# Kernel optimization log

Measured on AMD Instinct MI355X. Metric: run time of the kernel, lower is better.

Reference implementation:

```python
import math
import jax
import jax.numpy as jnp
from jax import lax

D_MODEL = 1024
BATCH = 16
SEQ = 2048
DEPTH = 4
DEC_BATCH = 2
DEC_SEQ = 8192

ATTN_HEADS = 8
ATTN_KV_HEADS = 2
HEAD_DIM = 64
ATTN_Q_WIDTH = ATTN_HEADS * HEAD_DIM
ATTN_KV_WIDTH = ATTN_KV_HEADS * HEAD_DIM
WINDOW = 128
ATTN_BLOCK = 128
NUM_BUCKETS = 32
MAX_DISTANCE = 128

GMLP_WIDTH = 512
GMLP_GROUPS = 4
GMLP_CHUNK = 128

SSD_INNER = 1024
SSD_HEAD_DIM = 64
SSD_HEADS = SSD_INNER // SSD_HEAD_DIM
SSD_GROUPS = 2
SSD_STATE = 128
SSD_CONV = 3
SSD_CHUNK = 128
SSD_XBC = SSD_INNER + 2 * SSD_GROUPS * SSD_STATE
N_DIR = 2

N_BRANCH = 3
FF_DIM = 4 * D_MODEL
EPS = 1e-6
NEG_INF = -1e30

IN_WIDTHS = (ATTN_Q_WIDTH, ATTN_KV_WIDTH, ATTN_KV_WIDTH, GMLP_WIDTH, GMLP_WIDTH,
             SSD_INNER, SSD_XBC, N_DIR * SSD_HEADS, N_BRANCH * D_MODEL)
IN_PROJ = sum(IN_WIDTHS)


def _split_points(widths):
    pts, acc = [], 0
    for w in widths[:-1]:
        acc += w
        pts.append(acc)
    return pts


def rms_f32(x, g):
    xf = x.astype(jnp.float32)
    return xf * lax.rsqrt(jnp.mean(xf * xf, axis=-1, keepdims=True) + EPS) * g.astype(jnp.float32)


def rms_norm(x, g):
    return rms_f32(x, g).astype(x.dtype)


def t5_bucket(rel):
    nb = NUM_BUCKETS // 2
    max_exact = nb // 2
    ret = jnp.where(rel > 0, nb, 0)
    n = jnp.abs(rel)
    n_safe = jnp.maximum(n, 1).astype(jnp.float32)
    large = max_exact + (jnp.log(n_safe / max_exact) / math.log(MAX_DISTANCE / max_exact)
                         * (nb - max_exact)).astype(jnp.int32)
    large = jnp.minimum(large, nb - 1)
    return ret + jnp.where(n < max_exact, n, large)


def window_attention(q, k, v, q_g, k_g, sink, rel_bias):
    b, s, _ = q.shape
    nb = s // ATTN_BLOCK
    grp = ATTN_HEADS // ATTN_KV_HEADS
    blk = ATTN_BLOCK
    qn = rms_f32(q.reshape(b, s, ATTN_HEADS, HEAD_DIM), q_g) * (HEAD_DIM ** -0.5)
    qn = qn.reshape(b, nb, blk, ATTN_KV_HEADS, grp, HEAD_DIM)
    kn = rms_f32(k.reshape(b, s, ATTN_KV_HEADS, HEAD_DIM), k_g)
    vv = v.reshape(b, s, ATTN_KV_HEADS, HEAD_DIM).astype(jnp.float32)

    def windows(t):
        tp = jnp.pad(t, ((0, 0), (blk, blk), (0, 0), (0, 0)))
        tb = tp.reshape(b, nb + 2, blk, ATTN_KV_HEADS, HEAD_DIM)
        return jnp.concatenate([tb[:, :-2], tb[:, 1:-1], tb[:, 2:]], axis=2)

    kw = windows(kn)
    vw = windows(vv)
    scores = jnp.einsum('bnqhgd,bnkhd->bnhgqk', qn, kw)
    qi = jnp.arange(blk)[:, None]
    ki = jnp.arange(3 * blk)[None, :]
    rel = ki - blk - qi
    bias = rel_bias[t5_bucket(rel)].astype(jnp.float32)
    bias = bias.transpose(2, 0, 1).reshape(ATTN_KV_HEADS, grp, blk, 3 * blk)
    key_pos = jnp.arange(nb)[:, None] * blk - blk + ki
    mask = (jnp.abs(rel) <= WINDOW)[None] & ((key_pos >= 0) & (key_pos < s))[:, None, :]
    scores = jnp.where(mask[None, :, None, None], scores + bias, NEG_INF)
    snk = sink.astype(jnp.float32).reshape(ATTN_KV_HEADS, grp)[None, None, :, :, None, None]
    m = jnp.maximum(jnp.max(scores, axis=-1, keepdims=True), snk)
    pr = jnp.exp(scores - m)
    denom = jnp.sum(pr, axis=-1, keepdims=True) + jnp.exp(snk - m)
    out = jnp.einsum('bnhgqk,bnkhd->bnqhgd', pr / denom, vw)
    return out.reshape(b, s, ATTN_Q_WIDTH)


def spatial_gating(u, v, ln_g, ln_b, w_s, b_s):
    b, s, _ = u.shape
    u = jax.nn.gelu(u)
    vf = jax.nn.gelu(v).astype(jnp.float32)
    mu = jnp.mean(vf, axis=-1, keepdims=True)
    var = jnp.mean(jnp.square(vf - mu), axis=-1, keepdims=True)
    vn = ((vf - mu) * lax.rsqrt(var + EPS) * ln_g.astype(jnp.float32) + ln_b.astype(jnp.float32)).astype(u.dtype)
    vn = vn.reshape(b, s // GMLP_CHUNK, GMLP_CHUNK, GMLP_GROUPS, GMLP_WIDTH // GMLP_GROUPS)
    sv = jnp.einsum('gts,bcsge->bctge', w_s, vn) + b_s.T[:, :, None]
    return u * sv.reshape(b, s, GMLP_WIDTH)


def ssd_chunked(x, dt, a, bm, cm):
    b, s, h, p = x.shape
    g = bm.shape[2]
    j = h // g
    nc = s // SSD_CHUNK
    L = SSD_CHUNK
    xdt = (x.astype(jnp.float32) * dt[..., None]).reshape(b, nc, L, g, j, p)
    acum = jnp.cumsum((dt * a).reshape(b, nc, L, g, j), axis=2)
    bc = bm.reshape(b, nc, L, g, SSD_STATE)
    cc = cm.reshape(b, nc, L, g, SSD_STATE)
    seg = acum[:, :, :, None] - acum[:, :, None, :]
    tri = jnp.tril(jnp.ones((L, L), dtype=bool))
    decay = jnp.exp(jnp.where(tri[:, :, None, None], seg, -jnp.inf))
    cb = jnp.einsum('bclgn,bcsgn->bclsg', cc, bc)
    y_diag = jnp.einsum('bclsg,bclsgj,bcsgjp->bclgjp', cb, decay, xdt)
    decay_to_end = jnp.exp(acum[:, :, -1:] - acum)
    states = jnp.einsum('bclgn,bclgj,bclgjp->bcgjpn', bc, decay_to_end, xdt)
    chunk_decay = jnp.exp(acum[:, :, -1])

    def step(carry, inp):
        st, dec = inp
        return carry * dec[..., None, None] + st, carry

    init = jnp.zeros((b, g, j, p, SSD_STATE), dtype=states.dtype)
    _, prev = lax.scan(step, init, (jnp.swapaxes(states, 0, 1), jnp.swapaxes(chunk_decay, 0, 1)))
    prev = jnp.swapaxes(prev, 0, 1)
    y_off = jnp.einsum('bclgn,bcgjpn,bclgj->bclgjp', cc, prev, jnp.exp(acum))
    return (y_diag + y_off).reshape(b, s, h, p)


def ssd_branch(z, xbc, dt_raw, conv_w, conv_b, dt_bias, a_log, d_skip, norm_g):
    b, s, _ = xbc.shape
    pad = SSD_CONV // 2
    xp = jnp.pad(xbc, ((0, 0), (pad, pad), (0, 0)))
    conv = conv_b + xp[:, 0:s] * conv_w[0]
    for i in range(1, SSD_CONV):
        conv = conv + xp[:, i:i + s] * conv_w[i]
    xbc = jax.nn.silu(conv)
    xs, bm, cm = jnp.split(xbc, [SSD_INNER, SSD_INNER + SSD_GROUPS * SSD_STATE], axis=-1)
    xs = xs.reshape(b, s, SSD_HEADS, SSD_HEAD_DIM)
    bm = bm.reshape(b, s, SSD_GROUPS, SSD_STATE)
    cm = cm.reshape(b, s, SSD_GROUPS, SSD_STATE)
    dt = jax.nn.softplus(dt_raw.astype(jnp.float32).reshape(b, s, N_DIR, SSD_HEADS) + dt_bias.astype(jnp.float32))
    a = -jnp.exp(a_log.astype(jnp.float32))
    y_fwd = ssd_chunked(xs, dt[:, :, 0], a[0], bm, cm)
    flip = lambda t: jnp.flip(t, axis=1)
    y_bwd = flip(ssd_chunked(flip(xs), flip(dt[:, :, 1]), a[1], flip(bm), flip(cm)))
    y = y_fwd + y_bwd + d_skip.astype(jnp.float32)[:, None] * xs.astype(jnp.float32)
    y = y.reshape(b, s, SSD_INNER) * jax.nn.silu(z.astype(jnp.float32))
    yn = rms_f32(y.reshape(b, s, SSD_GROUPS, SSD_INNER // SSD_GROUPS), norm_g.reshape(SSD_GROUPS, -1))
    return yn.reshape(b, s, SSD_INNER).astype(z.dtype)


def encoder_layer(x, rel_bias, p):
    b, s, _ = x.shape
    xn = rms_norm(x, p['norm_mix_g'])
    proj = xn @ p['w_in']
    q, k, v, gu, gv, z, xbc, dt_raw, gates = jnp.split(proj, _split_points(IN_WIDTHS), axis=-1)
    y_a = window_attention(q, k, v, p['q_norm_g'], p['k_norm_g'], p['attn_sink'], rel_bias).astype(x.dtype)
    y_b = spatial_gating(gu, gv, p['gmlp_ln_g'], p['gmlp_ln_b'], p['w_spatial'], p['b_spatial'])
    y_c = ssd_branch(z, xbc, dt_raw, p['conv_w'], p['conv_b'], p['dt_bias'], p['a_log'], p['d_skip'], p['ssd_norm_g'])
    gt = jax.nn.sigmoid(gates.astype(jnp.float32)).astype(x.dtype).reshape(b, s, N_BRANCH, D_MODEL)
    merged = (gt[:, :, 0] * (y_a @ p['w_up_attn'])
              + gt[:, :, 1] * (y_b @ p['w_up_gmlp'])
              + gt[:, :, 2] * (y_c @ p['w_up_ssd']))
    h = x + merged @ p['w_out']
    hn = rms_norm(h, p['norm_ff_g'])
    ff = jnp.square(jax.nn.relu(hn @ p['w_ff1'])) @ p['w_ff2']
    return h + ff


def setup_inputs(seed: int = 0) -> dict:
    key = jax.random.key(seed)
    ks = jax.random.split(key, 32)
    f32 = jnp.float32

    def nrm(k, shape, scale):
        return jax.random.normal(k, shape, f32) * scale

    def gain(k, shape):
        return 1.0 + 0.05 * jax.random.normal(k, shape, f32)

    dt0 = jnp.exp(jax.random.uniform(ks[15], (DEPTH, N_DIR, SSD_HEADS), f32, math.log(1e-3), math.log(1e-1)))
    return {
        'x_prompt': nrm(ks[0], (BATCH, SEQ, D_MODEL), 1.0),
        'x_sample': nrm(ks[1], (DEC_BATCH, DEC_SEQ, D_MODEL), 1.0),
        'rel_bias': nrm(ks[2], (NUM_BUCKETS, ATTN_HEADS), 0.5),
        'norm_mix_g': gain(ks[3], (DEPTH, D_MODEL)),
        'w_in': nrm(ks[4], (DEPTH, D_MODEL, IN_PROJ), D_MODEL ** -0.5),
        'q_norm_g': gain(ks[5], (DEPTH, HEAD_DIM)),
        'k_norm_g': gain(ks[6], (DEPTH, HEAD_DIM)),
        'attn_sink': nrm(ks[7], (DEPTH, ATTN_HEADS), 1.0),
        'gmlp_ln_g': gain(ks[8], (DEPTH, GMLP_WIDTH)),
        'gmlp_ln_b': nrm(ks[9], (DEPTH, GMLP_WIDTH), 0.02),
        'w_spatial': nrm(ks[10], (DEPTH, GMLP_GROUPS, GMLP_CHUNK, GMLP_CHUNK), GMLP_CHUNK ** -0.5),
        'b_spatial': gain(ks[11], (DEPTH, GMLP_GROUPS, GMLP_CHUNK)),
        'conv_w': nrm(ks[12], (DEPTH, SSD_CONV, SSD_XBC), SSD_CONV ** -0.5),
        'conv_b': nrm(ks[13], (DEPTH, SSD_XBC), 0.02),
        'dt_bias': dt0 + jnp.log(-jnp.expm1(-dt0)),
        'a_log': jnp.log(jax.random.uniform(ks[14], (DEPTH, N_DIR, SSD_HEADS), f32, 1.0, 16.0)),
        'd_skip': gain(ks[16], (DEPTH, SSD_HEADS)),
        'ssd_norm_g': gain(ks[17], (DEPTH, SSD_INNER)),
        'w_up_attn': nrm(ks[18], (DEPTH, ATTN_Q_WIDTH, D_MODEL), ATTN_Q_WIDTH ** -0.5),
        'w_up_gmlp': nrm(ks[19], (DEPTH, GMLP_WIDTH, D_MODEL), GMLP_WIDTH ** -0.5),
        'w_up_ssd': nrm(ks[20], (DEPTH, SSD_INNER, D_MODEL), SSD_INNER ** -0.5),
        'w_out': nrm(ks[21], (DEPTH, D_MODEL, D_MODEL), D_MODEL ** -0.5),
        'norm_ff_g': gain(ks[22], (DEPTH, D_MODEL)),
        'w_ff1': nrm(ks[23], (DEPTH, D_MODEL, FF_DIM), D_MODEL ** -0.5),
        'w_ff2': nrm(ks[24], (DEPTH, FF_DIM, D_MODEL), FF_DIM ** -0.5),
    }


def reference(x_prompt, x_sample, rel_bias, norm_mix_g, w_in, q_norm_g, k_norm_g, attn_sink,
              gmlp_ln_g, gmlp_ln_b, w_spatial, b_spatial, conv_w, conv_b, dt_bias, a_log, d_skip,
              ssd_norm_g, w_up_attn, w_up_gmlp, w_up_ssd, w_out, norm_ff_g, w_ff1, w_ff2):
    y_prompt = x_prompt
    y_sample = x_sample
    for l in range(DEPTH):
        p = {
            'norm_mix_g': norm_mix_g[l], 'w_in': w_in[l],
            'q_norm_g': q_norm_g[l], 'k_norm_g': k_norm_g[l], 'attn_sink': attn_sink[l],
            'gmlp_ln_g': gmlp_ln_g[l], 'gmlp_ln_b': gmlp_ln_b[l],
            'w_spatial': w_spatial[l], 'b_spatial': b_spatial[l],
            'conv_w': conv_w[l], 'conv_b': conv_b[l], 'dt_bias': dt_bias[l], 'a_log': a_log[l],
            'd_skip': d_skip[l], 'ssd_norm_g': ssd_norm_g[l],
# ... rest of the reference not shown
```

## Files before the change

kernel.hip:

```cpp
#include <hip/hip_runtime.h>
#include <hip/hip_fp16.h>
#include <hip/hip_cooperative_groups.h>
#include <type_traits>
namespace cg = cooperative_groups;

#ifndef MULTI_LAUNCH
#define MULTI_LAUNCH 0
#endif

typedef _Float16 h16;
using h16x8 = __attribute__((ext_vector_type(8))) _Float16;
using h16x4 = __attribute__((ext_vector_type(4))) _Float16;
using h16x2 = __attribute__((ext_vector_type(2))) _Float16;
using f32x4 = __attribute__((ext_vector_type(4))) float;

constexpr int LDP = 7456, TG = 16384, NLAYER = 4, LDH = 4160;
constexpr int CQ = 0, CK = 512, CV = 640, CGU = 768, CGV = 1280, CZ = 1792, CX = 2816, CDT = 4352, CG = 4384;
constexpr float EPS = 1e-6f;
constexpr long O_WIN = 0, O_UPA = 7456L * 1024, O_UPB = O_UPA + 524288, O_UPC = O_UPB + 524288, O_WOUT = O_UPC + 1048576,
               O_FF1 = O_WOUT + 1048576, O_FF2 = O_FF1 + 4194304, O_WSP = O_FF2 + 1024L * LDH, WL = O_WSP + 65536;
constexpr int SHM_GEMM = 131072, SHM_TOTAL = 163840, SHM_TAB = 162816;
constexpr int NSTEPS = 1 + 3 * 32;

#define PFIELDS(X)                                                                                                         \
  X(0, const float*, x_prompt) X(1, const float*, x_sample) X(2, const float*, rel_bias) X(3, const float*, norm_mix_g)    \
  X(4, const float*, w_in) X(5, const float*, q_norm_g) X(6, const float*, k_norm_g) X(7, const float*, attn_sink)         \
  X(8, const float*, gmlp_ln_g) X(9, const float*, gmlp_ln_b) X(10, const float*, w_spatial) X(11, const float*, b_spatial) \
  X(12, const float*, conv_w) X(13, const float*, conv_b) X(14, const float*, dt_bias) X(15, const float*, a_log)          \
  X(16, const float*, d_skip) X(17, const float*, ssd_norm_g) X(18, const float*, w_up_attn) X(19, const float*, w_up_gmlp) \
  X(20, const float*, w_up_ssd) X(21, const float*, w_out) X(22, const float*, norm_ff_g) X(23, const float*, w_ff1)       \
  X(24, const float*, w_ff2) X(25, float*, out) X(26, h16*, wt) X(27, h16*, proj) X(28, h16*, bufA) X(29, h16*, bufB)      \
  X(30, h16*, st) X(31, float*, rssX) X(32, float*, rssH) X(33, float*, dtbuf) X(34, float*, dec) X(35, float*, ssq) X(36, unsigned*, bar)
struct Params {
#define X(i, T, n) T n;
  PFIELDS(X)
#undef X
  int step_lo, step_hi;
};

__device__ __forceinline__ float wave_sum(float v) {
#pragma unroll
  for (int o = 32; o > 0; o >>= 1) v += __shfl_xor(v, o, 64);
  return v;
}
__device__ __forceinline__ float gelu_t(float x) {
  float u2 = 1.5957691216057308f * (x + 0.044715f * x * x * x);
  return x * __builtin_amdgcn_rcpf(1.f + __expf(-u2));
}
__device__ __forceinline__ float silu_f(float x) { return x * __builtin_amdgcn_rcpf(1.f + __expf(-x)); }
__device__ __forceinline__ float clampf(float x, float lo, float hi) { return fminf(fmaxf(x, lo), hi); }

__device__ __forceinline__ int opaque_tid() { int t = threadIdx.x; asm volatile("" : "+v"(t)); return t; }
__device__ __forceinline__ int opaque_bid() { int b = blockIdx.x; asm volatile("" : "+s"(b)); return b; }
#define CTX const int TIDX = opaque_tid(); const int BIDX = opaque_bid(); (void)TIDX; (void)BIDX

__device__ void prep_tile(const float* __restrict__ src, int K, int N, h16* __restrict__ dst, const float* __restrict__ scale,
                          int nt, int kt, char* shm, int ldd = 0) {
  CTX;
  float(*tile)[65] = (float(*)[65])shm;
  const int tid = TIDX;
  const int n0 = nt * 64, k0 = kt * 64;
  {
    int nn = tid & 63, kk0 = tid >> 6;
#pragma unroll
    for (int i = 0; i < 8; ++i) {
      int kk = kk0 + 8 * i;
      float v = 0.f;
      if (n0 + nn < N) {
        v = src[(size_t)(k0 + kk) * N + n0 + nn];
        if (scale) v *= scale[k0 + kk];
      }
      tile[kk][nn] = v;
    }
  }
  __syncthreads();
  {
    int kk = tid & 63, nn0 = tid >> 6;
#pragma unroll
    for (int i = 0; i < 8; ++i) {
      int nn = nn0 + 8 * i;
      if (n0 + nn < N) dst[(size_t)(n0 + nn) * (ldd ? ldd : K) + k0 + kk] = (h16)tile[kk][nn];
    }
  }
  __syncthreads();
}

__device__ void phase_prep(const Params& p, char* shm) {
  CTX;
  constexpr int T_IN = 117 * 16, T_UA = 16 * 8, T_UC = 16 * 16, T_F = 64 * 16, T_SP = 16;
  constexpr int PER = T_IN + 2 * T_UA + 2 * T_UC + 2 * T_F + T_SP;
  for (int item = BIDX; item < PER * NLAYER; item += gridDim.x) {
    int l = item / PER, r = item % PER;
    h16* wl = p.wt + (size_t)l * WL;
    if (r < T_IN) { prep_tile(p.w_in + (size_t)l * 1024 * LDP, 1024, LDP, wl + O_WIN, p.norm_mix_g + l * 1024, r / 16, r % 16, shm); continue; }
    r -= T_IN;
    if (r < T_UA) { prep_tile(p.w_up_attn + (size_t)l * 512 * 1024, 512, 1024, wl + O_UPA, nullptr, r / 8, r % 8, shm); continue; }
    r -= T_UA;
    if (r < T_UA) { prep_tile(p.w_up_gmlp + (size_t)l * 512 * 1024, 512, 1024, wl + O_UPB, nullptr, r / 8, r % 8, shm); continue; }
    r -= T_UA;
    if (r < T_UC) { int hf = r >> 7, rr = r & 127; prep_tile(p.w_up_ssd + (size_t)l * 1024 * 1024 + (size_t)hf * 512 * 1024, 512, 1024, wl + O_UPC + hf * 524288, p.ssd_norm_g + l * 1024 + hf * 512, rr / 8, rr % 8, shm); continue; }
    r -= T_UC;
    if (r < T_UC) { prep_tile(p.w_out + (size_t)l * 1024 * 1024, 1024, 1024, wl + O_WOUT, nullptr, r / 16, r % 16, shm); continue; }
    r -= T_UC;
    if (r < T_F) { prep_tile(p.w_ff1 + (size_t)l * 1024 * 4096, 1024, 4096, wl + O_FF1, p.norm_ff_g + l * 1024, r / 16, r % 16, shm); continue; }
    r -= T_F;
    if (r < T_F) { prep_tile(p.w_ff2 + (size_t)l * 4096 * 1024, 4096, 1024, wl + O_FF2, nullptr, r / 64, r % 64, shm, LDH); continue; }
    r -= T_F;
    {
      const float* s = p.w_spatial + (size_t)l * 65536 + r * 4096;
      h16* d = wl + O_WSP + r * 4096;
      for (int i = TIDX; i < 4096; i += 512) d[i] = (h16)s[i];
    }
  }
}

__device__ void phase_pre(const Params& p, int g) {
  CTX;
  const float* xin = (g < 2) ? p.x_prompt + (size_t)g * TG * 1024 : p.x_sample;
  float* xo = p.out + (size_t)g * TG * 1024;
  const int wid = TIDX >> 6, lane = TIDX & 63;
  for (int row = BIDX * 8 + wid; row < TG; row += gridDim.x * 8) {
    const float4* s4 = (const float4*)(xin + (size_t)row * 1024);
    float4* d4 = (float4*)(xo + (size_t)row * 1024);
    float ss = 0.f;
#pragma unroll
    for (int i = 0; i < 4; ++i) {
      int idx = i * 64 + lane;
      float4 v = s4[idx];
      d4[idx] = v;
      ss += v.x * v.x + v.y * v.y + v.z * v.z + v.w * v.w;
      h16x4 hv = {(h16)v.x, (h16)v.y, (h16)v.z, (h16)v.w};
      *(h16x4*)(p.bufA + (size_t)row * 1024 + idx * 4) = hv;
    }
    ss = wave_sum(ss);
    if (lane == 0) p.rssX[row] = ss;
  }
}

#define LAS __attribute__((address_space(3)))
constexpr int BK = 64, HALF = 128, HTB = HALF * BK * 2;
__device__ __forceinline__ int lds_byte(int r, int c) {
  const int st = (r >> 4) * 2 + (c >> 5), rr = r & 15, cc = c & 31, ob = rr * 64 + cc * 2;
  return st * 1024 + (ob ^ (((ob >> 9) & 1) << 5));
}
__device__ __forceinline__ void stage_rc(int b, int& R, int& C) {
  const int st = b / 1024, sb = b % 1024, swz = sb ^ (((sb >> 9) & 1) << 5);
  R = (st >> 1) * 16 + swz / 64;
  C = (st & 1) * 32 + (swz % 64) / 2;
}
__device__ __forceinline__ int perm32(int rho) { const int n = rho >> 4, i = rho & 15; return 8 * (i >> 2) + 4 * n + (i & 3); }

struct Unit { const char* A; const char* B; int pm, pn, seg; };

__device__ __forceinline__ void tile_map(int t, int total, int nN, int& pm, int& pn) {
  int base = t & ~255, i = t & 255;
  int R = min(256, total - base);
  int id = (R & 7) ? t : base + (i & 7) * (R >> 3) + (i >> 3);
  int band = id / (8 * nN), w = id % (8 * nN);
  pm = band * 8 + (w & 7);
  pn = w >> 3;
}

template <class Sched, class Epi>
__device__ __forceinline__ void gemm_phase(LAS unsigned char* lds, const int lda, const int ldb, const int nt, const Sched& S, const Epi& E) {
  CTX;
  const int tid = TIDX, wid = __builtin_amdgcn_readfirstlane(tid >> 6), lane = tid & 63, wr = wid >> 2, wc = wid & 3, fr = lane & 15, fq = lane >> 4;
  unsigned voffA[2], voffB[2];
#pragma unroll
  for (int i = 0; i < 2; ++i) {
    int R, C;
    stage_rc(tid * 16 + i * 8192, R, C);
    const int Rb = (R & ~31) + perm32(R & 31);
    voffA[i] = (unsigned)(R * lda + C) * 2u;
    voffB[i] = (unsigned)(Rb * ldb + C) * 2u;
  }
// ... 487 lines not shown
  }
}

__device__ void phase_gmlp(const Params& p, int l, char* shm, int dry) {
  CTX;
  constexpr int GP = 136;
  h16* vnT = (h16*)shm;
  h16* Ws = vnT + 128 * GP;
  float* mean_s = (float*)(Ws + 128 * GP);
  float* rstd_s = mean_s + 128;
  const int wid = TIDX >> 6, lane = TIDX & 63, fr = lane & 15, fq = lane >> 4;
  const float* lng = p.gmlp_ln_g + l * 512;
  const float* lnb = p.gmlp_ln_b + l * 512;
  const int nitems = (TG / 128) * 2;
  for (int item = BIDX; item < nitems; item += gridDim.x) {
    const int half = item & 1, t0 = (item >> 1) * 128;
    const int row = TIDX >> 2, part = TIDX & 3;
    const h16* rp = p.proj + (size_t)(t0 + row) * LDP + CGV;
    {
      float sum = 0.f, sq = 0.f;
#pragma unroll
      for (int c = 0; c < 128; c += 8) {
        h16x8 v = *(const h16x8*)(rp + part * 128 + c);
#pragma unroll
        for (int j = 0; j < 8; ++j) { float ge = gelu_t((float)v[j]); sum += ge; sq += ge * ge; }
      }
      sum += __shfl_xor(sum, 1, 64); sum += __shfl_xor(sum, 2, 64);
      sq += __shfl_xor(sq, 1, 64); sq += __shfl_xor(sq, 2, 64);
      float mean = sum * (1.f / 512.f);
      float var = fmaxf(sq * (1.f / 512.f) - mean * mean, 0.f);
      if (part == 0) { mean_s[row] = mean; rstd_s[row] = rsqrtf(var + EPS); }
    }
#pragma unroll 1
    for (int gi = 0; gi < 2; ++gi) {
      const int grp = half * 2 + gi;
      __syncthreads();
      {
        const float mean = mean_s[row], rstd = rstd_s[row];
#pragma unroll
        for (int c = 0; c < 32; c += 8) {
          int cl = part * 32 + c;
          h16x8 v = *(const h16x8*)(rp + grp * 128 + cl);
#pragma unroll
          for (int j = 0; j < 8; ++j) {
            float ge = gelu_t((float)v[j]);
            vnT[(cl + j) * GP + row] = (h16)((ge - mean) * rstd * lng[grp * 128 + cl + j] + lnb[grp * 128 + cl + j]);
          }
        }
        const h16* w = p.wt + (size_t)l * WL + O_WSP + grp * 16384;
#pragma unroll
        for (int k = 0; k < 4; ++k) {
          int e = (TIDX + k * 512) * 8, tt = e >> 7, s0 = e & 127;
          *(h16x8*)(Ws + tt * GP + s0) = *(const h16x8*)(w + e);
        }
      }
      __syncthreads();
      const int t = wid * 16 + fr;
      h16x8 bfrag[4];
#pragma unroll
      for (int ks = 0; ks < 4; ++ks) bfrag[ks] = *(const h16x8*)(Ws + t * GP + ks * 32 + fq * 8);
      const float bsv = p.b_spatial[(size_t)l * 512 + grp * 128 + t];
      h16* ubase = p.proj + (size_t)(t0 + t) * LDP + CGU + grp * 128 + 4 * fq;
      h16x4 uvs[8];
#pragma unroll
      for (int et = 0; et < 8; ++et) uvs[et] = *(const h16x4*)(ubase + et * 16);
#pragma unroll
      for (int et = 0; et < 8; ++et) {
        f32x4 acc = {0.f, 0.f, 0.f, 0.f};
#pragma unroll
        for (int ks = 0; ks < 4; ++ks)
          acc = __builtin_amdgcn_mfma_f32_16x16x32_f16(*(const h16x8*)(vnT + (et * 16 + fr) * GP + ks * 32 + fq * 8), bfrag[ks], acc, 0, 0, 0);
        h16* up = ubase + et * 16;
        h16x4 uv = uvs[et], ov;
#pragma unroll
        for (int j = 0; j < 4; ++j) ov[j] = (h16)(gelu_t((float)uv[j]) * (acc[j] + bsv));
        if (!dry) *(h16x4*)up = ov;
      }
    }
    __syncthreads();
  }
}

constexpr int SP = 136;

#define CT_S(k, LOG) ((TIDX + (k)*512) >> (LOG))
#define CT_C8(k, LOG) (((TIDX + (k)*512) & ((1 << (LOG)) - 1)) * 8)
#define XROW(s) (p.proj + (size_t)(t0 + (s)) * LDP + CX)
#define HP(s) (tl0 + (s) > 0)
#define HN(s) (tl0 + (s) < S - 1)
__device__ __forceinline__ int swz_off(int row, int col) { return row * SP + ((((col >> 3) ^ ((row >> 3) & 7)) << 3) | (col & 7)); }
struct Raw3 { h16x8 p, c, n; };
__device__ __forceinline__ Raw3 conv_load(const h16* rp, bool hp, bool hn) {
  const h16x8 zero = {0, 0, 0, 0, 0, 0, 0, 0};
  Raw3 r;
  r.c = *(const h16x8*)rp;
  r.p = *(const h16x8*)(hp ? rp - LDP : rp);
  r.n = *(const h16x8*)(hn ? rp + LDP : rp);
  r.p = hp ? r.p : zero;
  r.n = hn ? r.n : zero;
  return r;
}
__device__ __forceinline__ void conv_apply(const Raw3& r, const float4* __restrict__ cwS, float (&o)[8]) {
#pragma unroll
  for (int j = 0; j < 8; ++j) {
    const float4 w = cwS[j];
    float v = w.w + (float)r.p[j] * w.x + (float)r.c[j] * w.y + (float)r.n[j] * w.z;
    o[j] = silu_f(v);
  }
}
__device__ __forceinline__ void ssd_dt_cum(const Params& p, int l, int t0, int grp, float* dts, float* cums, int TIDX) {
#pragma unroll
  for (int i = TIDX; i < 2048; i += 512) {
    int tok = i >> 4, j = i & 15, col = (j >> 3) * 16 + grp * 8 + (j & 7);
    float v = p.dtbuf[(size_t)(t0 + tok) * 32 + col] + p.dt_bias[l * 32 + col];
    dts[j * 128 + tok] = (v > 20.f) ? v : log1pf(expf(v));
  }
  __syncthreads();
  const int wid = TIDX >> 6, lane = TIDX & 63;
#pragma unroll
  for (int k = 0; k < 2; ++k) {
    const int combo = wid * 2 + k, dir = combo >> 3;
    const float a = -expf(p.a_log[l * 32 + dir * 16 + grp * 8 + (combo & 7)]);
    const int e0 = lane * 2;
    const int ta = dir ? 127 - e0 : e0, tb = dir ? 126 - e0 : e0 + 1;
    float v0 = dts[combo * 128 + ta] * a, v1 = dts[combo * 128 + tb] * a;
    float s = v0 + v1;
#pragma unroll
    for (int o = 1; o < 64; o <<= 1) {
      float n = __shfl_up(s, o, 64);
      if (lane >= o) s += n;
    }
    cums[combo * 128 + tb] = s;
    cums[combo * 128 + ta] = s - v1;
  }
  __syncthreads();
}

__device__ void phase_ssd_state(const Params& p, int g, int l, char* shm) {
  CTX;
  const int S = (g < 2) ? 2048 : 8192;
  h16* BT = (h16*)shm;
  h16* XT = BT + 128 * SP;
  float* dts = (float*)(XT + 64 * SP);
  float* cums = dts + 2048;
  h16* wv = (h16*)(cums + 2048);
  float4* cwS = (float4*)(wv + 2048);
  const int wid = TIDX >> 6, lane = TIDX & 63, fr = lane & 15, fq = lane >> 4;
  const float* cw = p.conv_w + (size_t)l * 4608;
  const float* cb = p.conv_b + (size_t)l * 1536;
  for (int item = BIDX; item < 256; item += gridDim.x) {
    const int grp = item & 1, ch = item >> 1, t0 = ch * 128, tl0 = t0 & (S - 1);
#pragma unroll
    for (int i = TIDX; i < 640; i += 512) {
      int c = (i < 128) ? 1024 + grp * 128 + i : grp * 512 + (i - 128);
      cwS[i] = float4{cw[c], cw[1536 + c], cw[3072 + c], cb[c]};
    }
    Raw3 br[4];
#pragma unroll
    for (int k = 0; k < 4; ++k) { const int s = CT_S(k, 4); br[k] = conv_load(XROW(s) + 1024 + grp * 128 + CT_C8(k, 4), HP(s), HN(s)); }
    Raw3 xr[2];
#pragma unroll
    for (int k = 0; k < 2; ++k) { const int s = CT_S(k, 3); xr[k] = conv_load(XROW(s) + grp * 512 + CT_C8(k, 3), HP(s), HN(s)); }
    ssd_dt_cum(p, l, t0, grp, dts, cums, TIDX);
#pragma unroll
    for (int i = TIDX; i < 2048; i += 512) {
      int combo = i >> 7;
      float cend = cums[combo * 128 + ((combo >> 3) ? 0 : 127)];
      wv[i] = (h16)(__expf(cend - cums[i]) * dts[i]);
    }
    if (TIDX < 16) p.dec[(ch * 2 + grp) * 16 + TIDX] = __expf(cums[TIDX * 128 + ((TIDX >> 3) ? 0 : 127)]);
#pragma unroll
    for (int k = 0; k < 4; ++k) {
      float o[8];
      const int s = CT_S(k, 4), c8 = CT_C8(k, 4);
      conv_apply(br[k], cwS + c8, o);
#pragma unroll
      for (int j = 0; j < 8; ++j) BT[swz_off(c8 + j, s)] = (h16)o[j];
    }
    __syncthreads();
    h16x8 af[4];
#pragma unroll
    for (int ks = 0; ks < 4; ++ks) af[ks] = *(const h16x8*)(BT + swz_off(wid * 16 + fr, ks * 32 + fq * 8));
#pragma unroll 1
    for (int hh = 0; hh < 8; ++hh) {
      __syncthreads();
#pragma unroll
      for (int k = 0; k < 2; ++k) {
        float o[8];
        const int s = CT_S(k, 3), c8 = CT_C8(k, 3);
        conv_apply(xr[k], cwS + 128 + hh * 64 + c8, o);
#pragma unroll
        for (int j = 0; j < 8; ++j) XT[swz_off(c8 + j, s)] = (h16)o[j];
      }
      if (hh < 7) {
#pragma unroll
        for (int k = 0; k < 2; ++k) { const int s = CT_S(k, 3); xr[k] = conv_load(XROW(s) + grp * 512 + (hh + 1) * 64 + CT_C8(k, 3), HP(s), HN(s)); }
      }
      __syncthreads();
#pragma unroll
      for (int dir = 0; dir < 2; ++dir) {
        const int combo = dir * 8 + hh;
        h16* stp = p.st + ((((size_t)ch * 2 + grp) * 2 + dir) * 8 + hh) * 8192;
#pragma unroll
        for (int pt = 0; pt < 4; ++pt) {
          f32x4 acc = {0.f, 0.f, 0.f, 0.f};
#pragma unroll
          for (int ks = 0; ks < 4; ++ks) {
            h16x8 xb = *(const h16x8*)(XT + swz_off(pt * 16 + fr, ks * 32 + fq * 8)) * *(const h16x8*)(wv + combo * 128 + ks * 32 + fq * 8);
            acc = __builtin_amdgcn_mfma_f32_16x16x32_f16(af[ks], xb, acc, 0, 0, 0);
          }
          h16x4 o4 = {(h16)acc[0], (h16)acc[1], (h16)acc[2], (h16)acc[3]};
          *(h16x4*)(stp + (pt * 16 + fr) * 128 + wid * 16 + 4 * fq) = o4;
        }
      }
    }
    __syncthreads();
  }
}

template <int W>
__device__ __forceinline__ void ssd_scan_body(const Params& p, int g, int dry, int TIDX, int BIDX) {
  typedef _Float16 hv __attribute__((ext_vector_type(W)));
  const int S = (g < 2) ? 2048 : 8192, nc = S / 128, nseq = TG / S;
  constexpr int VPC = 8192 / W;
  const int total = nseq * 32 * VPC;
  for (int idx = BIDX * 512 + TIDX; idx < total; idx += gridDim.x * 512) {
    const int v = idx % VPC, combo = (idx / VPC) & 31, seq = idx / (VPC * 32), dir = (combo >> 3) & 1;
    float carry[W];
#pragma unroll
    for (int j = 0; j < W; ++j) carry[j] = 0.f;
    for (int i = 0; i < nc; i += 8) {
      hv L[8]; float d[8]; h16* ptr[8];
#pragma unroll
      for (int u = 0; u < 8; ++u) {
        int c = dir ? nc - 1 - (i + u) : (i + u);
        int chg = seq * nc + c;
        ptr[u] = p.st + ((size_t)chg * 32 + combo) * 8192 + v * W;
        L[u] = *(const hv*)ptr[u];
        d[u] = p.dec[chg * 32 + combo];
      }
#pragma unroll
      for (int u = 0; u < 8; ++u) {
        hv o;
#pragma unroll
        for (int j = 0; j < W; ++j) { o[j] = (h16)carry[j]; carry[j] = carry[j] * d[u] + (float)L[u][j]; }
        if (!dry) *(hv*)ptr[u] = o;
      }
    }
  }
}
__device__ void phase_ssd_scan(const Params& p, int g, int dry) {
  CTX;
  if (g < 2) ssd_scan_body<8>(p, g, dry, TIDX, BIDX);
  else ssd_scan_body<4>(p, g, dry, TIDX, BIDX);
}

__device__ void phase_ssd_out(const Params& p, int g, int l, char* shm, int dry) {
  CTX;
  const int S = (g < 2) ? 2048 : 8192;
  h16* Cs = (h16*)shm;
  h16* Bs = Cs + 128 * SP;
  h16* Sf = Bs;
  h16* Sb = Bs + 64 * SP;
  h16* XT = Bs + 128 * SP;
  h16* Ms = XT + 64 * SP;
  float* dts = (float*)(Ms + 128 * SP);
  float* cums = dts + 2048;
  float4* cwS = (float4*)(cums + 2048);
  const int wid = TIDX >> 6, lane = TIDX & 63, fr = lane & 15, fq = lane >> 4;
  const float* cw = p.conv_w + (size_t)l * 4608;
  const float* cb = p.conv_b + (size_t)l * 1536;
  for (int item = BIDX; item < 256; item += gridDim.x) {
    const int grp = item & 1, ch = item >> 1, t0 = ch * 128, tl0 = t0 & (S - 1);
#pragma unroll
    for (int i = TIDX; i < 768; i += 512) {
      int c = (i < 128) ? 1024 + grp * 128 + i : (i < 256) ? 1280 + grp * 128 + (i - 128) : grp * 512 + (i - 256);
      cwS[i] = float4{cw[c], cw[1536 + c], cw[3072 + c], cb[c]};
    }
    Raw3 br[4];
#pragma unroll
    for (int k = 0; k < 4; ++k) { const int s = CT_S(k, 4); br[k] = conv_load(XROW(s) + 1024 + grp * 128 + CT_C8(k, 4), HP(s), HN(s)); }
    ssd_dt_cum(p, l, t0, grp, dts, cums, TIDX);
#pragma unroll
    for (int k = 0; k < 4; ++k) {
      float o[8];
      const int s = CT_S(k, 4), c8 = CT_C8(k, 4);
      conv_apply(br[k], cwS + c8, o);
      h16x8 ov;
#pragma unroll
      for (int j = 0; j < 8; ++j) ov[j] = (h16)o[j];
      *(h16x8*)(Bs + s * SP + c8) = ov;
    }
#pragma unroll
    for (int k = 0; k < 4; ++k) { const int s = CT_S(k, 4); br[k] = conv_load(XROW(s) + 1280 + grp * 128 + CT_C8(k, 4), HP(s), HN(s)); }
    Raw3 xr[2];
#pragma unroll
    for (int k = 0; k < 2; ++k) { const int s = CT_S(k, 3); xr[k] = conv_load(XROW(s) + grp * 512 + CT_C8(k, 3), HP(s), HN(s)); }
    const int sc8 = (TIDX & 15) * 8;
    const h16* stb = p.st + (((size_t)ch * 2 + grp) * 2) * 8 * 8192;
#pragma unroll
    for (int k = 0; k < 4; ++k) {
      float o[8];
      const int s = CT_S(k, 4), c8 = CT_C8(k, 4);
      conv_apply(br[k], cwS + 128 + c8, o);
      h16x8 ov;
#pragma unroll
      for (int j = 0; j < 8; ++j) ov[j] = (h16)o[j];
      *(h16x8*)(Cs + s * SP + c8) = ov;
    }
    __syncthreads();
    const int lcol = wid * 16 + fr;
    f32x4 cbT[8];
#pragma unroll
    for (int st = 0; st < 8; ++st) {
      f32x4 acc = {0.f, 0.f, 0.f, 0.f};
#pragma unroll
      for (int ks = 0; ks < 4; ++ks) {
        h16x8 a = *(const h16x8*)(Bs + (st * 16 + fr) * SP + ks * 32 + fq * 8);
        acc = __builtin_amdgcn_mfma_f32_16x16x32_f16(a, *(const h16x8*)(Cs + lcol * SP + ks * 32 + fq * 8), acc, 0, 0, 0);
      }
      cbT[st] = acc;
    }
    float ssq_acc = 0.f;
    h16* zrow = p.proj + (size_t)(t0 + lcol) * LDP + CZ + grp * 512 + 4 * fq;
#pragma unroll 1
    for (int hh = 0; hh < 8; ++hh) {
      __syncthreads();
      h16x8 sfr[4];
#pragma unroll
      for (int k = 0; k < 4; ++k) {
        int task = TIDX + k * 512, which = task >> 10, r = (task >> 4) & 63;
        sfr[k] = *(const h16x8*)(stb + ((size_t)which * 8 + hh) * 8192 + r * 128 + sc8);
      }
#pragma unroll
      for (int k = 0; k < 2; ++k) {
        float o[8];
        const int s = CT_S(k, 3), c8 = CT_C8(k, 3);
        conv_apply(xr[k], cwS + 256 + hh * 64 + c8, o);
#pragma unroll
        for (int j = 0; j < 8; ++j) XT[swz_off(c8 + j, s)] = (h16)o[j];
      }
      h16x4 zv[4];
#pragma unroll
      for (int pt = 0; pt < 4; ++pt) zv[pt] = *(const h16x4*)(zrow + hh * 64 + pt * 16);
      const float cfl = cums[hh * 128 + lcol], cbl = cums[(8 + hh) * 128 + lcol];
#pragma unroll
      for (int st = 0; st < 8; ++st) {
        const int s0 = st * 16 + 4 * fq;
        f32x4 cfs = *(const f32x4*)(cums + hh * 128 + s0), cbs = *(const f32x4*)(cums + (8 + hh) * 128 + s0);
        f32x4 dfs = *(const f32x4*)(dts + hh * 128 + s0), dbs = *(const f32x4*)(dts + (8 + hh) * 128 + s0);
        h16x4 mv;
#pragma unroll
        for (int j = 0; j < 4; ++j) {
          const int s = s0 + j;
          float e = (s <= lcol) ? cfl - cfs[j] : cbl - cbs[j];
          float d = (s <= lcol) ? dfs[j] : dbs[j];
          float v = __expf(e) * d;
          if (s == lcol) v = dfs[j] + dbs[j];
          mv[j] = (h16)(cbT[st][j] * v);
        }
        *(h16x4*)(Ms + lcol * SP + s0) = mv;
      }
#pragma unroll
      for (int k = 0; k < 4; ++k) {
        int task = TIDX + k * 512, which = task >> 10, r = (task >> 4) & 63;
        *(h16x8*)((which ? Sb : Sf) + r * SP + sc8) = sfr[k];
      }
      __syncthreads();
      if (hh < 7) {
#pragma unroll
        for (int k = 0; k < 2; ++k) { const int s = CT_S(k, 3); xr[k] = conv_load(XROW(s) + grp * 512 + (hh + 1) * 64 + CT_C8(k, 3), HP(s), HN(s)); }
      }
      h16x8 mfrag[4];
#pragma unroll
      for (int ks = 0; ks < 4; ++ks) mfrag[ks] = *(const h16x8*)(Ms + lcol * SP + ks * 32 + fq * 8);
      const float ecf = __expf(cfl), ecb = __expf(cbl), Dk = p.d_skip[l * 16 + grp * 8 + hh];
#pragma unroll
      for (int pt = 0; pt < 4; ++pt) {
        f32x4 aY = {0.f, 0.f, 0.f, 0.f}, aF = aY, aB = aY;
#pragma unroll
        for (int ks = 0; ks < 4; ++ks) {
          const int o = (pt * 16 + fr) * SP + ks * 32 + fq * 8;
          aY = __builtin_amdgcn_mfma_f32_16x16x32_f16(*(const h16x8*)(XT + swz_off(pt * 16 + fr, ks * 32 + fq * 8)), mfrag[ks], aY, 0, 0, 0);
          const h16x8 cf = *(const h16x8*)(Cs + lcol * SP + ks * 32 + fq * 8);
          aF = __builtin_amdgcn_mfma_f32_16x16x32_f16(*(const h16x8*)(Sf + o), cf, aF, 0, 0, 0);
          aB = __builtin_amdgcn_mfma_f32_16x16x32_f16(*(const h16x8*)(Sb + o), cf, aB, 0, 0, 0);
        }
        const int p0 = pt * 16 + 4 * fq;
        h16x4 ov;
#pragma unroll
        for (int j = 0; j < 4; ++j) {
          float x = (float)XT[swz_off(p0 + j, lcol)];
          float y = aY[j] + ecf * aF[j] + ecb * aB[j] + Dk * x;
          float gt = y * silu_f((float)zv[pt][j]);
          ssq_acc += gt * gt;
          ov[j] = (h16)gt;
        }
        if (!dry) *(h16x4*)(zrow + hh * 64 + pt * 16) = ov;
      }
    }
    ssq_acc += __shfl_xor(ssq_acc, 16, 64);
    ssq_acc += __shfl_xor(ssq_acc, 32, 64);
    if (fq == 0 && !dry) p.ssq[(size_t)(t0 + lcol) * 2 + grp] = ssq_acc;
    __syncthreads();
  }
}

#define XB_TMO 128
#define XB_XCNT(j) (256 + 64 * (j))
#define XB_XSUB(j) (1280 + 64 * (j))
#define XB_XGEN(j) (2304 + 64 * (j))
#define XB_TOP 3328
#define XB_TOPGEN 3392
#define XCD_BAR_WORDS 3456
#define XB_SPIN_CAP (1u << 20)
__device__ __forceinline__ unsigned xb_ld(unsigned* p) { return __hip_atomic_load(p, __ATOMIC_RELAXED, __HIP_MEMORY_SCOPE_AGENT); }
__device__ __forceinline__ unsigned xb_add(unsigned* p, unsigned v) { return __hip_atomic_fetch_add(p, v, __ATOMIC_RELAXED, __HIP_MEMORY_SCOPE_AGENT); }
__device__ __forceinline__ unsigned xb_xcc_id() { return (unsigned)__builtin_amdgcn_s_getreg((3 << 11) | 20) & 0xFu; }
#define XB_SPIN(cond, bar)                                                                        \
  do {                                                                                            \
    unsigned _sp = 0;                                                                             \
    while (cond) {                                                                                \
      __builtin_amdgcn_s_sleep(1);                                                                \
      if ((++_sp & 255u) == 0u) {                                                                 \
        if (xb_ld(&(bar)[XB_TMO])) break;                                                         \
        if (_sp > XB_SPIN_CAP) { atomicAdd(&(bar)[XB_TMO], 1u); break; }                          \
      }                                                                                           \
    }                                                                                             \
  } while (0)
__device__ __forceinline__ void xcd_barrier_complete(unsigned* bar, unsigned x, unsigned& nloc, unsigned& nx) {
  const unsigned G = gridDim.x;
  unsigned sum, cnt, mine, sp = 0u;
  for (;;) {
    sum = 0u; cnt = 0u; mine = 0u;
#pragma unroll
    for (unsigned j = 0; j < 16; ++j) { const unsigned c = xb_ld(&bar[XB_XCNT(j)]); sum += c; cnt += (c > 0u) ? 1u : 0u; mine = (j == x) ? c : mine; }
    if (sum == G) break;
    __builtin_amdgcn_s_sleep(1);
    if ((++sp & 255u) == 0u) { if (xb_ld(&bar[XB_TMO])) break; if (sp > XB_SPIN_CAP) { atomicAdd(&bar[XB_TMO], 1u); break; } }
  }
  nloc = mine > 0u ? mine : 1u; nx = cnt > 0u ? cnt : 1u;
}
__device__ __forceinline__ void xcd_barrier(unsigned* bar, unsigned x, volatile LAS unsigned* st) {
  asm volatile("s_waitcnt vmcnt(0)" ::: "memory");
  __syncthreads();
  if (threadIdx.x == 0) {
    __builtin_amdgcn_s_waitcnt(0);
    unsigned nloc = st[0], nx = st[1];
    if (nloc == 0u) { xcd_barrier_complete(bar, x, nloc, nx); st[0] = nloc; st[1] = nx; }
    const unsigned old = xb_add(&bar[XB_XSUB(x)], 1u);
    const unsigned gen = old / nloc;
    if (old + 1u == (gen + 1u) * nloc) {
      __builtin_amdgcn_fence(__ATOMIC_RELEASE, "agent");
      asm volatile("s_waitcnt vmcnt(0)" ::: "memory");
      const unsigned og = xb_add(&bar[XB_TOP], 1u);
      const unsigned tg = og / nx;
      if (og + 1u == (tg + 1u) * nx) xb_add(&bar[XB_TOPGEN], 1u);
      else XB_SPIN(xb_ld(&bar[XB_TOPGEN]) == tg, bar);
      __builtin_amdgcn_fence(__ATOMIC_ACQUIRE, "agent");
      xb_add(&bar[XB_XGEN(x)], 1u);
      asm volatile("s_waitcnt vmcnt(0)" ::: "memory");
    } else {
      XB_SPIN(xb_ld(&bar[XB_XGEN(x)]) == gen, bar);
      __builtin_amdgcn_fence(__ATOMIC_ACQUIRE, "agent");
      asm volatile("s_waitcnt vmcnt(0)" ::: "memory");
    }
  }
  __syncthreads();
}

__device__ __forceinline__ unsigned long long rd_tab(const unsigned* tab, int i) {
  unsigned lo = __builtin_amdgcn_readfirstlane(tab[2 * i]), hi = __builtin_amdgcn_readfirstlane(tab[2 * i + 1]);
  return ((unsigned long long)hi << 32) | lo;
}
template <class T> __device__ __forceinline__ T* as_global(unsigned long long v) {
  return (T*)(__attribute__((address_space(1))) T*)v;
}
__device__ __forceinline__ Params load_params(const unsigned* tab) {
  Params q;
#define X(i, T, n) q.n = as_global<std::remove_pointer_t<T>>(rd_tab(tab, i));
  PFIELDS(X)
#undef X
  q.step_lo = 0; q.step_hi = 0;
  return q;
}
#define LP const Params p = load_params(tab)
__device__ void run_step(const unsigned* tab, int s, char* shm) {
  if (s == 0) { { LP; phase_prep(p, shm); } { LP; phase_pre(p, 0); } return; }
  s -= 1;
  const int g = s >> 5, r = s & 31;
  const int l = r >> 3, ph = r & 7;
  switch (ph) {
    case 0: { LP; phase_inproj(p, l, shm); } break;
    case 1:
      if (blockIdx.x & 1) { { LP; phase_gmlp(p, l, shm, 0); } { LP; phase_ssd_state(p, g, l, shm); } }
      else { { LP; phase_ssd_state(p, g, l, shm); } { LP; phase_gmlp(p, l, shm, 0); } }
      break;
    case 2:
      if (blockIdx.x & 1) { { LP; phase_attn(p, g, l, shm, 0); } { LP; phase_ssd_scan(p, g, 0); } }
      else { { LP; phase_ssd_scan(p, g, 0); } { LP; phase_attn(p, g, l, shm, 0); } }
      break;
    case 3: { LP; phase_ssd_out(p, g, l, shm, 0); } break;
    case 4: { LP; phase_merge(p, l, shm); } break;
    case 5: { LP; phase_wout(p, g, l, shm); } break;
    case 6: { LP; phase_ff1(p, l, shm); } break;
    default: { { LP; phase_ff2(p, g, l, shm); } if (l == NLAYER - 1 && g < 2) { LP; phase_pre(p, g + 1); } } break;
  }
}

__global__ void __launch_bounds__(512, 2) mega(Params p) {
  extern __shared__ __attribute__((aligned(16))) char shm[];
  unsigned long long* tab = (unsigned long long*)(shm + SHM_TAB);
  volatile LAS unsigned* bst = (volatile LAS unsigned*)(LAS unsigned*)(shm + SHM_TAB - 16);
  if (threadIdx.x == 0) {
#define X(i, T, n) tab[i] = (unsigned long long)p.n;
    PFIELDS(X)
#undef X
    bst[0] = 0u; bst[1] = 0u;
  }
  const int lo = p.step_lo, hi = p.step_hi;
  unsigned* bar = p.bar;
  const unsigned xcc = xb_xcc_id();
  __syncthreads();
  if (threadIdx.x == 0) (void)xb_add(&bar[XB_XCNT(xcc)], 1u);
  for (int s = lo; s < hi; ++s) {
    if (s > lo) {
      if (s == lo + 1) cg::this_grid().sync();
      else xcd_barrier(as_global<unsigned>(rd_tab((const unsigned*)tab, 36)), xcc, bst);
    }
    run_step((const unsigned*)tab, s, shm);
  }
}

extern "C" void kernel_launch(void* const* d_in, const int* in_sizes, int n_in, void* d_out, int out_size, void* d_ws,
                              size_t ws_size, hipStream_t stream) {
  Params p{};
  {
    const float** fp = (const float**)&p;
    for (int i = 0; i < 25; ++i) fp[i] = (const float*)d_in[i];
  }
  p.out = (float*)d_out;
  char* ws = (char*)d_ws;
  size_t off = 0;
  p.wt = (h16*)(ws + off); off += (size_t)NLAYER * WL * 2;
  p.proj = (h16*)(ws + off); off += (size_t)TG * LDP * 2;
  p.bufA = (h16*)(ws + off); off += (size_t)TG * 1024 * 2;
  p.bufB = (h16*)(ws + off); off += (size_t)TG * 1024 * 2;
  p.st = (h16*)(ws + off); off += (size_t)64 << 20;
  p.rssX = (float*)(ws + off); off += (size_t)TG * 4;
  p.rssH = (float*)(ws + off); off += (size_t)TG * 4;
  p.dtbuf = (float*)(ws + off); off += (size_t)TG * 32 * 4;
  p.dec = (float*)(ws + off); off += (size_t)128 * 32 * 4;
  p.ssq = (float*)(ws + off); off += (size_t)TG * 2 * 4;
  p.bar = (unsigned*)(ws + off); off += (size_t)XCD_BAR_WORDS * 4;
  static int grid_blocks = 0;
  if (!grid_blocks) {
    (void)hipFuncSetAttribute((const void*)mega, hipFuncAttributeMaxDynamicSharedMemorySize, SHM_TOTAL);
    int dev = 0, cus = 0, per_cu = 0;
    (void)hipGetDevice(&dev);
    (void)hipDeviceGetAttribute(&cus, hipDeviceAttributeMultiprocessorCount, dev);
    (void)hipOccupancyMaxActiveBlocksPerMultiprocessor(&per_cu, mega, 512, SHM_TOTAL);
    grid_blocks = cus * per_cu;
    if (grid_blocks > 256 || grid_blocks <= 0) grid_blocks = 256;
  }
  (void)hipMemsetAsync(p.bar, 0, (size_t)XCD_BAR_WORDS * 4, stream);
#if MULTI_LAUNCH
  for (int s = 0; s < NSTEPS; ++s) {
    p.step_lo = s;
    p.step_hi = s + 1;
    hipLaunchKernelGGL(mega, dim3(grid_blocks), dim3(512), SHM_TOTAL, stream, p);
  }
#else
  p.step_lo = 0;
  p.step_hi = NSTEPS;
  void* args[] = {&p};
  (void)hipLaunchCooperativeKernel((void*)mega, dim3(grid_blocks), dim3(512), args, SHM_TOTAL, stream);
#endif
}
```

Measured before the change: 11.76 ms.

## Spread per-layer weight prep across early steps and simplify SSD conv tile layout

Weight preparation (transpose/convert to fp16) used to run for all four layers in step 0. It is now split per layer: layer 0 is prepped in step 0 and layers 1-3 are interleaved into steps 1-3 of the first group, ordered before or after the main phase by block parity. This is meant to overlap the prep work with the SSD, gMLP and attention phases and shorten the startup step. The SSD conv loads also switch to a thread-to-row mapping with unswizzled LDS layout and hoist the next xr prefetch earlier. Dropping the swizzle may introduce LDS bank conflicts.

```diff
diff --git a/kernel.hip b/kernel.hip
--- a/kernel.hip
+++ b/kernel.hip
@@ -85,12 +85,12 @@
   __syncthreads();
 }
 
-__device__ void phase_prep(const Params& p, char* shm) {
+__device__ void phase_prep(const Params& p, char* shm, int l_lo, int l_hi) {
   CTX;
   constexpr int T_IN = 117 * 16, T_UA = 16 * 8, T_UC = 16 * 16, T_F = 64 * 16, T_SP = 16;
   constexpr int PER = T_IN + 2 * T_UA + 2 * T_UC + 2 * T_F + T_SP;
-  for (int item = BIDX; item < PER * NLAYER; item += gridDim.x) {
-    int l = item / PER, r = item % PER;
+  for (int item = BIDX; item < PER * (l_hi - l_lo); item += gridDim.x) {
+    int l = l_lo + item / PER, r = item % PER;
     h16* wl = p.wt + (size_t)l * WL;
     if (r < T_IN) { prep_tile(p.w_in + (size_t)l * 1024 * LDP, 1024, LDP, wl + O_WIN, p.norm_mix_g + l * 1024, r / 16, r % 16, shm); continue; }
     r -= T_IN;
@@ -744,13 +744,6 @@
 }
 
 constexpr int SP = 136;
-
-#define CT_S(k, LOG) ((TIDX + (k)*512) >> (LOG))
-#define CT_C8(k, LOG) (((TIDX + (k)*512) & ((1 << (LOG)) - 1)) * 8)
-#define XROW(s) (p.proj + (size_t)(t0 + (s)) * LDP + CX)
-#define HP(s) (tl0 + (s) > 0)
-#define HN(s) (tl0 + (s) < S - 1)
-__device__ __forceinline__ int swz_off(int row, int col) { return row * SP + ((((col >> 3) ^ ((row >> 3) & 7)) << 3) | (col & 7)); }
 struct Raw3 { h16x8 p, c, n; };
 __device__ __forceinline__ Raw3 conv_load(const h16* rp, bool hp, bool hn) {
   const h16x8 zero = {0, 0, 0, 0, 0, 0, 0, 0};
@@ -817,12 +810,15 @@
       int c = (i < 128) ? 1024 + grp * 128 + i : grp * 512 + (i - 128);
       cwS[i] = float4{cw[c], cw[1536 + c], cw[3072 + c], cb[c]};
     }
+    const int cs = TIDX & 127, cc8 = (TIDX >> 7) * 8;
+    const bool hp = tl0 + cs > 0, hn = tl0 + cs < S - 1;
+    const h16* xrow = p.proj + (size_t)(t0 + cs) * LDP + CX;
     Raw3 br[4];
 #pragma unroll
-    for (int k = 0; k < 4; ++k) { const int s = CT_S(k, 4); br[k] = conv_load(XROW(s) + 1024 + grp * 128 + CT_C8(k, 4), HP(s), HN(s)); }
+    for (int k = 0; k < 4; ++k) br[k] = conv_load(xrow + 1024 + grp * 128 + cc8 + k * 32, hp, hn);
     Raw3 xr[2];
 #pragma unroll
-    for (int k = 0; k < 2; ++k) { const int s = CT_S(k, 3); xr[k] = conv_load(XROW(s) + grp * 512 + CT_C8(k, 3), HP(s), HN(s)); }
+    for (int k = 0; k < 2; ++k) xr[k] = conv_load(xrow + grp * 512 + cc8 + k * 32, hp, hn);
     ssd_dt_cum(p, l, t0, grp, dts, cums, TIDX);
 #pragma unroll
     for (int i = TIDX; i < 2048; i += 512) {
@@ -834,29 +830,27 @@
 #pragma unroll
     for (int k = 0; k < 4; ++k) {
       float o[8];
-      const int s = CT_S(k, 4), c8 = CT_C8(k, 4);
-      conv_apply(br[k], cwS + c8, o);
-#pragma unroll
-      for (int j = 0; j < 8; ++j) BT[swz_off(c8 + j, s)] = (h16)o[j];
+      conv_apply(br[k], cwS + cc8 + k * 32, o);
+#pragma unroll
+      for (int j = 0; j < 8; ++j) BT[(cc8 + k * 32 + j) * SP + cs] = (h16)o[j];
     }
     __syncthreads();
     h16x8 af[4];
 #pragma unroll
-    for (int ks = 0; ks < 4; ++ks) af[ks] = *(const h16x8*)(BT + swz_off(wid * 16 + fr, ks * 32 + fq * 8));
+    for (int ks = 0; ks < 4; ++ks) af[ks] = *(const h16x8*)(BT + (wid * 16 + fr) * SP + ks * 32 + fq * 8);
 #pragma unroll 1
     for (int hh = 0; hh < 8; ++hh) {
       __syncthreads();
 #pragma unroll
       for (int k = 0; k < 2; ++k) {
         float o[8];
-        const int s = CT_S(k, 3), c8 = CT_C8(k, 3);
-        conv_apply(xr[k], cwS + 128 + hh * 64 + c8, o);
-#pragma unroll
-        for (int j = 0; j < 8; ++j) XT[swz_off(c8 + j, s)] = (h16)o[j];
+        conv_apply(xr[k], cwS + 128 + hh * 64 + cc8 + k * 32, o);
+#pragma unroll
+        for (int j = 0; j < 8; ++j) XT[(cc8 + k * 32 + j) * SP + cs] = (h16)o[j];
       }
       if (hh < 7) {
 #pragma unroll
-        for (int k = 0; k < 2; ++k) { const int s = CT_S(k, 3); xr[k] = conv_load(XROW(s) + grp * 512 + (hh + 1) * 64 + CT_C8(k, 3), HP(s), HN(s)); }
+        for (int k = 0; k < 2; ++k) xr[k] = conv_load(xrow + grp * 512 + (hh + 1) * 64 + cc8 + k * 32, hp, hn);
       }
       __syncthreads();
 #pragma unroll
@@ -868,7 +862,7 @@
           f32x4 acc = {0.f, 0.f, 0.f, 0.f};
 #pragma unroll
           for (int ks = 0; ks < 4; ++ks) {
-            h16x8 xb = *(const h16x8*)(XT + swz_off(pt * 16 + fr, ks * 32 + fq * 8)) * *(const h16x8*)(wv + combo * 128 + ks * 32 + fq * 8);
+            h16x8 xb = *(const h16x8*)(XT + (pt * 16 + fr) * SP + ks * 32 + fq * 8) * *(const h16x8*)(wv + combo * 128 + ks * 32 + fq * 8);
             acc = __builtin_amdgcn_mfma_f32_16x16x32_f16(af[ks], xb, acc, 0, 0, 0);
           }
           h16x4 o4 = {(h16)acc[0], (h16)acc[1], (h16)acc[2], (h16)acc[3]};
@@ -939,36 +933,37 @@
       int c = (i < 128) ? 1024 + grp * 128 + i : (i < 256) ? 1280 + grp * 128 + (i - 128) : grp * 512 + (i - 256);
       cwS[i] = float4{cw[c], cw[1536 + c], cw[3072 + c], cb[c]};
     }
+    const int cs = TIDX & 127, cc8 = (TIDX >> 7) * 8;
+    const bool hp = tl0 + cs > 0, hn = tl0 + cs < S - 1;
+    const h16* xrow = p.proj + (size_t)(t0 + cs) * LDP + CX;
     Raw3 br[4];
 #pragma unroll
-    for (int k = 0; k < 4; ++k) { const int s = CT_S(k, 4); br[k] = conv_load(XROW(s) + 1024 + grp * 128 + CT_C8(k, 4), HP(s), HN(s)); }
+    for (int k = 0; k < 4; ++k) br[k] = conv_load(xrow + 1024 + grp * 128 + cc8 + k * 32, hp, hn);
     ssd_dt_cum(p, l, t0, grp, dts, cums, TIDX);
 #pragma unroll
     for (int k = 0; k < 4; ++k) {
       float o[8];
-      const int s = CT_S(k, 4), c8 = CT_C8(k, 4);
-      conv_apply(br[k], cwS + c8, o);
+      conv_apply(br[k], cwS + cc8 + k * 32, o);
       h16x8 ov;
 #pragma unroll
       for (int j = 0; j < 8; ++j) ov[j] = (h16)o[j];
-      *(h16x8*)(Bs + s * SP + c8) = ov;
-    }
-#pragma unroll
-    for (int k = 0; k < 4; ++k) { const int s = CT_S(k, 4); br[k] = conv_load(XROW(s) + 1280 + grp * 128 + CT_C8(k, 4), HP(s), HN(s)); }
+      *(h16x8*)(Bs + cs * SP + cc8 + k * 32) = ov;
+    }
+#pragma unroll
+    for (int k = 0; k < 4; ++k) br[k] = conv_load(xrow + 1280 + grp * 128 + cc8 + k * 32, hp, hn);
     Raw3 xr[2];
 #pragma unroll
-    for (int k = 0; k < 2; ++k) { const int s = CT_S(k, 3); xr[k] = conv_load(XROW(s) + grp * 512 + CT_C8(k, 3), HP(s), HN(s)); }
+    for (int k = 0; k < 2; ++k) xr[k] = conv_load(xrow + grp * 512 + cc8 + k * 32, hp, hn);
     const int sc8 = (TIDX & 15) * 8;
     const h16* stb = p.st + (((size_t)ch * 2 + grp) * 2) * 8 * 8192;
 #pragma unroll
     for (int k = 0; k < 4; ++k) {
       float o[8];
-      const int s = CT_S(k, 4), c8 = CT_C8(k, 4);
-      conv_apply(br[k], cwS + 128 + c8, o);
+      conv_apply(br[k], cwS + 128 + cc8 + k * 32, o);
       h16x8 ov;
 #pragma unroll
       for (int j = 0; j < 8; ++j) ov[j] = (h16)o[j];
-      *(h16x8*)(Cs + s * SP + c8) = ov;
+      *(h16x8*)(Cs + cs * SP + cc8 + k * 32) = ov;
     }
     __syncthreads();
     const int lcol = wid * 16 + fr;
@@ -997,10 +992,13 @@
 #pragma unroll
       for (int k = 0; k < 2; ++k) {
         float o[8];
-        const int s = CT_S(k, 3), c8 = CT_C8(k, 3);
-        conv_apply(xr[k], cwS + 256 + hh * 64 + c8, o);
-#pragma unroll
-        for (int j = 0; j < 8; ++j) XT[swz_off(c8 + j, s)] = (h16)o[j];
+        conv_apply(xr[k], cwS + 256 + hh * 64 + cc8 + k * 32, o);
+#pragma unroll
+        for (int j = 0; j < 8; ++j) XT[(cc8 + k * 32 + j) * SP + cs] = (h16)o[j];
+      }
+      if (hh < 7) {
+#pragma unroll
+        for (int k = 0; k < 2; ++k) xr[k] = conv_load(xrow + grp * 512 + (hh + 1) * 64 + cc8 + k * 32, hp, hn);
       }
       h16x4 zv[4];
 #pragma unroll
@@ -1029,10 +1027,6 @@
         *(h16x8*)((which ? Sb : Sf) + r * SP + sc8) = sfr[k];
       }
       __syncthreads();
-      if (hh < 7) {
-#pragma unroll
-        for (int k = 0; k < 2; ++k) { const int s = CT_S(k, 3); xr[k] = conv_load(XROW(s) + grp * 512 + (hh + 1) * 64 + CT_C8(k, 3), HP(s), HN(s)); }
-      }
       h16x8 mfrag[4];
 #pragma unroll
       for (int ks = 0; ks < 4; ++ks) mfrag[ks] = *(const h16x8*)(Ms + lcol * SP + ks * 32 + fq * 8);
@@ -1043,7 +1037,7 @@
 #pragma unroll
         for (int ks = 0; ks < 4; ++ks) {
           const int o = (pt * 16 + fr) * SP + ks * 32 + fq * 8;
-          aY = __builtin_amdgcn_mfma_f32_16x16x32_f16(*(const h16x8*)(XT + swz_off(pt * 16 + fr, ks * 32 + fq * 8)), mfrag[ks], aY, 0, 0, 0);
+          aY = __builtin_amdgcn_mfma_f32_16x16x32_f16(*(const h16x8*)(XT + o), mfrag[ks], aY, 0, 0, 0);
           const h16x8 cf = *(const h16x8*)(Cs + lcol * SP + ks * 32 + fq * 8);
           aF = __builtin_amdgcn_mfma_f32_16x16x32_f16(*(const h16x8*)(Sf + o), cf, aF, 0, 0, 0);
           aB = __builtin_amdgcn_mfma_f32_16x16x32_f16(*(const h16x8*)(Sb + o), cf, aB, 0, 0, 0);
@@ -1052,7 +1046,7 @@
         h16x4 ov;
 #pragma unroll
         for (int j = 0; j < 4; ++j) {
-          float x = (float)XT[swz_off(p0 + j, lcol)];
+          float x = (float)XT[(p0 + j) * SP + lcol];
           float y = aY[j] + ecf * aF[j] + ecb * aB[j] + Dk * x;
           float gt = y * silu_f((float)zv[pt][j]);
           ssq_acc += gt * gt;
@@ -1147,26 +1141,37 @@
   return q;
 }
 #define LP const Params p = load_params(tab)
-__device__ void run_step(const unsigned* tab, int s, char* shm) {
-  if (s == 0) { { LP; phase_prep(p, shm); } { LP; phase_pre(p, 0); } return; }
-  s -= 1;
-  const int g = s >> 5, r = s & 31;
-  const int l = r >> 3, ph = r & 7;
-  switch (ph) {
-    case 0: { LP; phase_inproj(p, l, shm); } break;
-    case 1:
-      if (blockIdx.x & 1) { { LP; phase_gmlp(p, l, shm, 0); } { LP; phase_ssd_state(p, g, l, shm); } }
-      else { { LP; phase_ssd_state(p, g, l, shm); } { LP; phase_gmlp(p, l, shm, 0); } }
-      break;
-    case 2:
-      if (blockIdx.x & 1) { { LP; phase_attn(p, g, l, shm, 0); } { LP; phase_ssd_scan(p, g, 0); } }
-      else { { LP; phase_ssd_scan(p, g, 0); } { LP; phase_attn(p, g, l, shm, 0); } }
-      break;
-    case 3: { LP; phase_ssd_out(p, g, l, shm, 0); } break;
-    case 4: { LP; phase_merge(p, l, shm); } break;
-    case 5: { LP; phase_wout(p, g, l, shm); } break;
-    case 6: { LP; phase_ff1(p, l, shm); } break;
-    default: { { LP; phase_ff2(p, g, l, shm); } if (l == NLAYER - 1 && g < 2) { LP; phase_pre(p, g + 1); } } break;
+__device__ void run_step(const unsigned* tab, const int s, char* shm) {
+#pragma unroll 1
+  for (int k = 0; k < 2; ++k) {
+    int g = 0, l = 0, ph = 9, pl = -1;
+    if (s == 0) pl = 0;
+    else {
+      const int t = s - 1, r = t & 31;
+      g = t >> 5; l = r >> 3; ph = r & 7;
+      if (g == 0 && l == 0 && ph >= 1 && ph <= 3) pl = ph;
+    }
+    const bool prep_first = (s == 0) || (blockIdx.x & 1);
+    const int code = (k == 0) ? ((pl >= 0 && prep_first) ? 8 : ph) : ((s == 0) ? 10 : (pl < 0 ? 9 : (prep_first ? ph : 8)));
+    switch (code) {
+      case 0: { LP; phase_inproj(p, l, shm); } break;
+      case 1:
+        if (blockIdx.x & 1) { { LP; phase_gmlp(p, l, shm, 0); } { LP; phase_ssd_state(p, g, l, shm); } }
+        else { { LP; phase_ssd_state(p, g, l, shm); } { LP; phase_gmlp(p, l, shm, 0); } }
+        break;
+      case 2:
+        if (blockIdx.x & 1) { { LP; phase_attn(p, g, l, shm, 0); } { LP; phase_ssd_scan(p, g, 0); } }
+        else { { LP; phase_ssd_scan(p, g, 0); } { LP; phase_attn(p, g, l, shm, 0); } }
+        break;
+      case 3: { LP; phase_ssd_out(p, g, l, shm, 0); } break;
+      case 4: { LP; phase_merge(p, l, shm); } break;
+      case 5: { LP; phase_wout(p, g, l, shm); } break;
+      case 6: { LP; phase_ff1(p, l, shm); } break;
+      case 7: { { LP; phase_ff2(p, g, l, shm); } if (l == NLAYER - 1 && g < 2) { LP; phase_pre(p, g + 1); } } break;
+      case 8: { LP; phase_prep(p, shm, pl, pl + 1); } break;
+      case 10: { LP; phase_pre(p, 0); } break;
+      default: break;
+    }
   }
 }
 
```

New measurement: 11.75 ms. No clear change (-0.1%).
